# Optimization experiments

Hardware: AMD Instinct MI355X
Metric: run time of the kernel (lower is better)

## Reference

```python
"""Hybrid bidirectional encoder trunk: DEPTH layers of parallel head groups.

Each layer: RMSNorm -> one combined input projection whose columns are split among
three head groups (A: grouped-query attention with per-head RMS-normalised q/k and
2-D axial rotary over the token grid; B: multi-head latent attention with low-rank
compressed q/kv and a decoupled axial-rotary key shared across heads; C: differential
attention with learned lambda and symmetric ALiBi) -> concatenation over head groups
-> one output projection -> residual add; then RMSNorm -> gated MLP with a centred
depthwise width-3 convolution between up-projection and activation -> residual add.
A final RMSNorm closes the trunk.

Input  x: (BATCH, SEQ, D_MODEL) float32; per-layer weights stacked on a leading DEPTH axis.
Output   : (BATCH, SEQ, D_MODEL).
"""
import math
import jax, jax.numpy as jnp
from jax import lax
import numpy as np

D_MODEL = 1024
BATCH = 8
SEQ = 4096
DEPTH = 2

GRID_W = 64
Q_BLOCK = 128
HEAD_DIM = 64
N_HEADS_A = 8
N_KV_A = 2
N_HEADS_B = 4
MLA_Q_RANK = 192
MLA_KV_RANK = 128
MLA_NOPE = 64
MLA_ROPE = 32
MLA_V = 64
N_HEADS_C = 4
DIFF_QK = 32
DIFF_V = 64
D_FF = 2816
CONV_W = 3
ROPE_BASE = 10000.0
EPS = 1e-6
A_WIDTH = N_HEADS_A * HEAD_DIM + 2 * N_KV_A * HEAD_DIM
B_WIDTH = MLA_Q_RANK + MLA_KV_RANK + MLA_ROPE
C_WIDTH = 2 * N_HEADS_C * 2 * DIFF_QK + N_HEADS_C * DIFF_V
IN_WIDTH = A_WIDTH + B_WIDTH + C_WIDTH
MIX_WIDTH = N_HEADS_A * HEAD_DIM + N_HEADS_B * MLA_V + N_HEADS_C * DIFF_V


def rmsnorm(x, g):
    xf = x.astype(jnp.float32)
    y = xf * lax.rsqrt(jnp.mean(xf * xf, axis=-1, keepdims=True) + EPS)
    return (y * g.astype(jnp.float32)).astype(x.dtype)


def softmax_f32(logits, scale, dtype):
    return jax.nn.softmax(logits.astype(jnp.float32) * scale, axis=-1).astype(dtype)


def axial_rope_tables(rows, cols, dim):
    nf = dim // 4
    inv = ROPE_BASE ** (-jnp.arange(nf, dtype=jnp.float32) / nf)
    ar = rows.astype(jnp.float32)[:, None] * inv
    ac = cols.astype(jnp.float32)[:, None] * inv
    return (jnp.cos(ar), jnp.sin(ar), jnp.cos(ac), jnp.sin(ac))


def _rotate(v, c, s):
    h = v.shape[-1] // 2
    v1, v2 = v[..., :h], v[..., h:]
    return jnp.concatenate([v1 * c - v2 * s, v2 * c + v1 * s], axis=-1)


def apply_axial_rope(x, tabs):
    S = x.shape[1]
    shp = (S,) + (1,) * (x.ndim - 3) + (-1,)
    cr, sr, cc, sc = [t.reshape(shp) for t in tabs]
    xf = x.astype(jnp.float32)
    half = x.shape[-1] // 2
    out = jnp.concatenate([_rotate(xf[..., :half], cr, sr), _rotate(xf[..., half:], cc, sc)], axis=-1)
    return out.astype(x.dtype)


def to_blocks(x):
    B, S = x.shape[:2]
    return jnp.moveaxis(x.reshape((B, S // Q_BLOCK, Q_BLOCK) + x.shape[2:]), 1, 0)


def from_blocks(o):
    nb, B, blk = o.shape[:3]
    return jnp.moveaxis(o, 0, 1).reshape((B, nb * blk) + o.shape[3:])


def gqa_axial_mixer(qa, ka, va, q_gain, k_gain, tabs):
    B, S, _ = qa.shape
    G = N_HEADS_A // N_KV_A
    q = apply_axial_rope(rmsnorm(qa.reshape(B, S, N_HEADS_A, HEAD_DIM), q_gain), tabs)
    k = apply_axial_rope(rmsnorm(ka.reshape(B, S, N_KV_A, HEAD_DIM), k_gain), tabs)
    v = va.reshape(B, S, N_KV_A, HEAD_DIM)
    scale = HEAD_DIM ** -0.5

    def block(qb):
        qg = qb.reshape(qb.shape[0], Q_BLOCK, N_KV_A, G, HEAD_DIM)
        logits = jnp.einsum('bqkgd,bskd->bkgqs', qg, k)
        p = softmax_f32(logits, scale, v.dtype)
        o = jnp.einsum('bkgqs,bskd->bqkgd', p, v)
        return o.reshape(qb.shape[0], Q_BLOCK, N_HEADS_A * HEAD_DIM)

    return from_blocks(lax.map(block, to_blocks(q)))


def mla_mixer(cq, ckv, kr, q_gain, w_uq, kv_gain, w_ukv, tabs):
    B, S, _ = cq.shape
    q = (rmsnorm(cq, q_gain) @ w_uq).reshape(B, S, N_HEADS_B, MLA_NOPE + MLA_ROPE)
    qn = q[..., :MLA_NOPE]
    qr = apply_axial_rope(q[..., MLA_NOPE:], tabs)
    kv = (rmsnorm(ckv, kv_gain) @ w_ukv).reshape(B, S, N_HEADS_B, MLA_NOPE + MLA_V)
    kn, v = kv[..., :MLA_NOPE], kv[..., MLA_NOPE:]
    kr = apply_axial_rope(kr, tabs)
    scale = (MLA_NOPE + MLA_ROPE) ** -0.5

    def block(args):
        qnb, qrb = args
        logits = jnp.einsum('bqhd,bshd->bhqs', qnb, kn) + jnp.einsum('bqhr,bsr->bhqs', qrb, kr)
        p = softmax_f32(logits, scale, v.dtype)
        return jnp.einsum('bhqs,bshe->bqhe', p, v)

    o = from_blocks(lax.map(block, (to_blocks(qn), to_blocks(qr))))
    return o.reshape(B, S, N_HEADS_B * MLA_V)


def diff_alibi_mixer(qc, kc, vc, lq1, lk1, lq2, lk2, subln, lam_init, pos):
    B, S, _ = qc.shape
    q = qc.reshape(B, S, N_HEADS_C, 2, DIFF_QK)
    k = kc.reshape(B, S, N_HEADS_C, 2, DIFF_QK)
    v = vc.reshape(B, S, N_HEADS_C, DIFF_V)
    f32 = jnp.float32
    lam = (jnp.exp(jnp.sum(lq1.astype(f32) * lk1.astype(f32)))
           - jnp.exp(jnp.sum(lq2.astype(f32) * lk2.astype(f32))) + lam_init)
    slopes = 2.0 ** (-8.0 * jnp.arange(1, N_HEADS_C + 1, dtype=f32) / N_HEADS_C)
    scale = DIFF_QK ** -0.5

    def block(args):
        qb, qp = args
        logits = jnp.einsum('bqhid,bshid->bhiqs', qb, k).astype(f32) * scale
        bias = -slopes[:, None, None, None] * jnp.abs(qp[:, None] - pos[None, :])[None, None]
        p = jax.nn.softmax(logits + bias, axis=-1)
        a = (p[:, :, 0] - lam * p[:, :, 1]).astype(v.dtype)
        return jnp.einsum('bhqs,bshe->bqhe', a, v)

    o = from_blocks(lax.map(block, (to_blocks(q), pos.reshape(S // Q_BLOCK, Q_BLOCK))))
    o = rmsnorm(o, subln) * (1.0 - lam_init)
    return o.reshape(B, S, N_HEADS_C * DIFF_V)


def conv_gated_mlp(h, w_up, conv_w, conv_b, w_down):
    u = h @ w_up
    up = jnp.pad(u, ((0, 0), (1, 1), (0, 0)))
    u = up[:, :-2] * conv_w[0] + up[:, 1:-1] * conv_w[1] + up[:, 2:] * conv_w[2] + conv_b
    g, val = u[..., :D_FF], u[..., D_FF:]
    return (jax.nn.silu(g) * val) @ w_down


def setup_inputs(seed: int = 0) -> dict:
    key = jax.random.key(seed)
    ks = jax.random.split(key, 21)

    def nrm(k, shape, scale):
        return scale * jax.random.normal(k, shape, jnp.float32)

    def gain(k, shape):
        return 1.0 + 0.02 * jax.random.normal(k, shape, jnp.float32)

    L = DEPTH
    return dict(
        x=jax.random.normal(ks[0], (BATCH, SEQ, D_MODEL), jnp.float32),
        norm_attn=gain(ks[1], (L, D_MODEL)),
        w_in=nrm(ks[2], (L, D_MODEL, IN_WIDTH), D_MODEL ** -0.5),
        q_norm_a=gain(ks[3], (L, HEAD_DIM)),
        k_norm_a=gain(ks[4], (L, HEAD_DIM)),
        q_a_norm_b=gain(ks[5], (L, MLA_Q_RANK)),
        w_uq_b=nrm(ks[6], (L, MLA_Q_RANK, N_HEADS_B * (MLA_NOPE + MLA_ROPE)), MLA_Q_RANK ** -0.5),
        kv_a_norm_b=gain(ks[7], (L, MLA_KV_RANK)),
        w_ukv_b=nrm(ks[8], (L, MLA_KV_RANK, N_HEADS_B * (MLA_NOPE + MLA_V)), MLA_KV_RANK ** -0.5),
        lambda_q1_c=nrm(ks[9], (L, DIFF_QK), 0.1),
        lambda_k1_c=nrm(ks[10], (L, DIFF_QK), 0.1),
        lambda_q2_c=nrm(ks[11], (L, DIFF_QK), 0.1),
        lambda_k2_c=nrm(ks[12], (L, DIFF_QK), 0.1),
        subln_c=gain(ks[13], (L, DIFF_V)),
        w_out=nrm(ks[14], (L, MIX_WIDTH, D_MODEL), MIX_WIDTH ** -0.5),
        norm_ffn=gain(ks[15], (L, D_MODEL)),
        w_up=nrm(ks[16], (L, D_MODEL, 2 * D_FF), D_MODEL ** -0.5),
        conv_w=nrm(ks[17], (L, CONV_W, 2 * D_FF), CONV_W ** -0.5),
        conv_b=nrm(ks[18], (L, 2 * D_FF), 0.01),
        w_down=nrm(ks[19], (L, D_FF, D_MODEL), D_FF ** -0.5),
        final_norm=gain(ks[20], (D_MODEL,)),
    )


def reference(x, norm_attn, w_in, q_norm_a, k_norm_a, q_a_norm_b, w_uq_b, kv_a_norm_b, w_ukv_b,
              lambda_q1_c, lambda_k1_c, lambda_q2_c, lambda_k2_c, subln_c, w_out,
              norm_ffn, w_up, conv_w, conv_b, w_down, final_norm):
    B, S, _ = x.shape
    ROWS = S // GRID_W
    rows = jnp.repeat(jnp.arange(ROWS, dtype=jnp.int32), GRID_W)
    cols = jnp.tile(jnp.arange(GRID_W, dtype=jnp.int32), ROWS)
    tabs_a = axial_rope_tables(rows, cols, HEAD_DIM)
    tabs_b = axial_rope_tables(rows, cols, MLA_ROPE)
    pos = jnp.arange(S, dtype=jnp.float32)
    sizes = [N_HEADS_A * HEAD_DIM, N_KV_A * HEAD_DIM, N_KV_A * HEAD_DIM,
             MLA_Q_RANK, MLA_KV_RANK, MLA_ROPE,
             N_HEADS_C * 2 * DIFF_QK, N_HEADS_C * 2 * DIFF_QK, N_HEADS_C * DIFF_V]
    splits = [int(c) for c in np.cumsum(sizes)[:-1]]

    for l in range(DEPTH):
        lam_init = 0.8 - 0.6 * math.exp(-0.3 * l)
        h = rmsnorm(x, norm_attn[l])
        z = h @ w_in[l]
        qa, ka, va, cq, ckv, kr, qc, kc, vc = jnp.split(z, splits, axis=-1)
        o_a = gqa_axial_mixer(qa, ka, va, q_norm_a[l], k_norm_a[l], tabs_a)
        o_b = mla_mixer(cq, ckv, kr, q_a_norm_b[l], w_uq_b[l], kv_a_norm_b[l], w_ukv_b[l], tabs_b)
        o_c = diff_alibi_mixer(qc, kc, vc, lambda_q1_c[l], lambda_k1_c[l], lambda_q2_c[l],
                               lambda_k2_c[l], subln_c[l], lam_init, pos)
        x = x + jnp.concatenate([o_a, o_b, o_c], axis=-1) @ w_out[l]
        h = rmsnorm(x, norm_ffn[l])
        x = x + conv_gated_mlp(h, w_up[l], conv_w[l], conv_b[l], w_down[l])

    return rmsnorm(x, final_norm)
```

## Files before the change

kernel.hip:

```cpp
#include <hip/hip_runtime.h>
#include <hip/hip_cooperative_groups.h>
#include <stdint.h>
#include <math.h>
#include <stdio.h>
namespace cg = cooperative_groups;

typedef unsigned short bf16_t;
typedef short bf16x8 __attribute__((ext_vector_type(8)));
typedef short s16x4 __attribute__((ext_vector_type(4)));
typedef float f32x4 __attribute__((ext_vector_type(4)));
typedef float f32x16 __attribute__((ext_vector_type(16)));
typedef unsigned u32x4 __attribute__((ext_vector_type(4)));
typedef unsigned u32x2 __attribute__((ext_vector_type(2)));
typedef __bf16 bf2_t __attribute__((ext_vector_type(2)));
typedef float f32x2 __attribute__((ext_vector_type(2)));
#define DI __device__ __forceinline__

constexpr int M_TOK = 32768, SEQ = 4096, DM = 1024, INW = 1888, INWP = 2048, DFF = 2816, DFF2 = 5632;
constexpr float EPS = 1e-6f;
constexpr float LOG2E = 1.4426950408889634f;
constexpr int NTHR = 512, NWAVE = NTHR / 64;
constexpr int XLD = 1024 + 64, ALD = DFF + 64;

constexpr size_t SZ_WIN = (size_t)2 * INWP * XLD * 2, SZ_WUQ = (size_t)2 * 512 * 192 * 2, SZ_WUKV = (size_t)2 * 512 * 128 * 2,
                 SZ_WOUT = (size_t)2 * 1024 * XLD * 2, SZ_WUP = (size_t)2 * DFF2 * XLD * 2, SZ_WDN = (size_t)2 * 1024 * ALD * 2;
constexpr size_t OFF_WIN = 0, OFF_WUQ = OFF_WIN + SZ_WIN, OFF_WUKV = OFF_WUQ + SZ_WUQ, OFF_WOUT = OFF_WUKV + SZ_WUKV,
                 OFF_WUP = OFF_WOUT + SZ_WOUT, OFF_WDN = OFF_WUP + SZ_WUP, OFF_TAB = OFF_WDN + SZ_WDN, OFF_XB = OFF_TAB + 16384;
constexpr size_t OFF_SSX = OFF_XB + (size_t)M_TOK * XLD * 2, OFF_SSCQ = OFF_SSX + (size_t)M_TOK * 16 * 4, OFF_SSCKV = OFF_SSCQ + (size_t)M_TOK * 4 * 4,
                 OFF_BIG = OFF_SSCKV + (size_t)M_TOK * 2 * 4;
constexpr size_t OFF_QA = OFF_BIG, OFF_KA = OFF_QA + (size_t)M_TOK * 512 * 2,
                 OFF_VA = OFF_KA + (size_t)M_TOK * 128 * 2, OFF_CQ = OFF_VA + (size_t)M_TOK * 128 * 2, OFF_CKV = OFF_CQ + (size_t)M_TOK * 192 * 2,
                 OFF_QB = OFF_CKV + (size_t)M_TOK * 128 * 2, OFF_KB = OFF_QB + (size_t)M_TOK * 384 * 2, OFF_VB = OFF_KB + (size_t)M_TOK * 384 * 2,
                 OFF_QC = OFF_VB + (size_t)M_TOK * 256 * 2, OFF_KC = OFF_QC + (size_t)M_TOK * 256 * 2, OFF_VC = OFF_KC + (size_t)M_TOK * 256 * 2,
                 OFF_MIX = OFF_VC + (size_t)M_TOK * 256 * 2, OFF_END1 = OFF_MIX + (size_t)M_TOK * XLD * 2;
constexpr size_t OFF_ACT = OFF_BIG, OFF_END2 = OFF_ACT + (size_t)M_TOK * ALD * 2;
constexpr size_t OFF_BAR = ((OFF_END1 > OFF_END2 ? OFF_END1 : OFF_END2) + 255) & ~(size_t)255;
static_assert(OFF_BAR + 16384 <= (size_t)512 * 1024 * 1024, "workspace");

struct Params {
    const float *x, *norm_attn, *w_in, *qn_a, *kn_a, *qan_b, *w_uq, *kvn_b, *w_ukv, *lq1, *lk1, *lq2, *lk2, *subln, *w_out, *norm_ffn, *w_up,
        *conv_w, *conv_b, *w_down, *final_norm;
    float* out;
    unsigned char* ws;
};

DI unsigned pk2(float a, float b) { f32x2 v = {a, b}; bf2_t r = __builtin_convertvector(v, bf2_t); return __builtin_bit_cast(unsigned, r); }
DI void unpack8(u32x4 r, float* v) {
    v[0] = __uint_as_float(r.x << 16); v[1] = __uint_as_float(r.x & 0xffff0000u);
    v[2] = __uint_as_float(r.y << 16); v[3] = __uint_as_float(r.y & 0xffff0000u);
    v[4] = __uint_as_float(r.z << 16); v[5] = __uint_as_float(r.z & 0xffff0000u);
    v[6] = __uint_as_float(r.w << 16); v[7] = __uint_as_float(r.w & 0xffff0000u);
}
DI u32x4 pack8(const float* v) { u32x4 r; r.x = pk2(v[0], v[1]); r.y = pk2(v[2], v[3]); r.z = pk2(v[4], v[5]); r.w = pk2(v[6], v[7]); return r; }
DI int tid_opaque(int wv) { int t; asm volatile("v_mbcnt_lo_u32_b32 %0, -1, 0\n\tv_mbcnt_hi_u32_b32 %0, -1, %0" : "=v"(t)); return t | (wv << 6); }
DI int bid_opaque() { int b = blockIdx.x; asm volatile("" : "+s"(b)); return b; }
DI float shflx(float v, int mask, int lane) { return __int_as_float(__builtin_amdgcn_ds_bpermute((lane ^ mask) << 2, __float_as_int(v))); }
DI float wave_sum(float v, int lane) {
#pragma unroll
    for (int o = 32; o >= 1; o >>= 1) v += shflx(v, o, lane);
    return v;
}

template <bool UPPERM>
DI void prep_weight(const float* __restrict__ W, const float* __restrict__ gain, bf16_t* __restrict__ Wt, int ldw, int K, int N, int Npad, int gtid, int gthreads) {
    const int total = Npad * (K / 8);
    for (int idx = gtid; idx < total; idx += gthreads) {
        const int n = idx % Npad, kc = idx / Npad;
        int ns = n;
        if (UPPERM) { const int j = n >> 8, r = n & 255; ns = (r < 128) ? (128 * j + r) : (DFF + 128 * j + r - 128); }
        float v[8];
#pragma unroll
        for (int j = 0; j < 8; ++j) { const int k = kc * 8 + j; v[j] = (n < N) ? W[(size_t)k * N + ns] * (gain ? gain[k] : 1.0f) : 0.f; }
        *(u32x4*)(Wt + (size_t)n * ldw + kc * 8) = pack8(v);
    }
}

DI void convert_x(const float* X, bf16_t* XB, float* SSX, int wv) {
    const int tid_ = tid_opaque(wv);
    const int lane = tid_ & 63, gw = bid_opaque() * NWAVE + (tid_ >> 6), nw = gridDim.x * NWAVE;
    for (int row = gw; row < M_TOK; row += nw) {
        const f32x4* xr = (const f32x4*)(X + (size_t)row * 1024);
        float ss = 0.f;
#pragma unroll
        for (int i = 0; i < 4; ++i) {
            const f32x4 v = xr[lane + 64 * i];
            ss += v[0] * v[0] + v[1] * v[1] + v[2] * v[2] + v[3] * v[3];
            u32x2 w; w.x = pk2(v[0], v[1]); w.y = pk2(v[2], v[3]);
            *(u32x2*)(XB + (size_t)row * XLD + (lane + 64 * i) * 4) = w;
        }
        ss = wave_sum(ss, lane);
        if (lane < 16) SSX[(size_t)row * 16 + lane] = (lane == 0) ? ss : 0.f;
    }
}
DI void final_norm(const bf16_t* XB, float* Out, const float* __restrict__ g, const float* SSX, int wv) {
    const int tid_ = tid_opaque(wv);
    const int lane = tid_ & 63, gw = bid_opaque() * NWAVE + (tid_ >> 6), nw = gridDim.x * NWAVE;
    for (int row = gw; row < M_TOK; row += nw) {
        float ss = (lane < 16) ? SSX[(size_t)row * 16 + lane] : 0.f;
        ss = wave_sum(ss, lane);
        const float rstd = rsqrtf(ss * (1.0f / 1024.0f) + EPS);
        f32x4* orow = (f32x4*)(Out + (size_t)row * 1024);
#pragma unroll
        for (int i = 0; i < 4; ++i) {
            const u32x2 w = *(const u32x2*)(XB + (size_t)row * XLD + (lane + 64 * i) * 4);
            f32x4 r; r[0] = __uint_as_float(w.x << 16); r[1] = __uint_as_float(w.x & 0xffff0000u); r[2] = __uint_as_float(w.y << 16); r[3] = __uint_as_float(w.y & 0xffff0000u);
            const f32x4 gv = ((const f32x4*)g)[lane + 64 * i];
            orow[lane + 64 * i] = r * rstd * gv;
        }
    }
}
DI float row_rstd(const float* ssx, int m) {
    const f32x4* pp = (const f32x4*)(ssx + (size_t)m * 16);
    const f32x4 a = (pp[0] + pp[1]) + (pp[2] + pp[3]);
    return rsqrtf(((a[0] + a[1]) + (a[2] + a[3])) * (1.0f / 1024.0f) + EPS);
}

constexpr int GSTR = 128, GOP = 256 * GSTR;
constexpr int SMEM_BYTES = 4 * GOP;
constexpr int SMEM_CONV = 256 * 132 * 4;
constexpr int SMEM_TOTAL = SMEM_CONV > SMEM_BYTES ? SMEM_CONV : SMEM_BYTES;

DI void gemm_mainloop(const bf16_t* __restrict__ Ab, const unsigned (&aoff)[4], const bool (&av)[4], const bf16_t* __restrict__ Bb, unsigned boff, int ldb, int nk, unsigned char* smem, f32x4 (&acc)[8][4], int tid) {
    const int lane = tid & 63, wid = tid >> 6, wr = wid >> 2, wc = wid & 3;
    const int lrow = tid >> 3, lc = tid & 7;
    u32x4 ra[4], rb[4];
#pragma unroll
    for (int i = 0; i < 8; ++i)
#pragma unroll
        for (int j = 0; j < 4; ++j) acc[i][j] = (f32x4){0.f, 0.f, 0.f, 0.f};
    const u32x4 zero4 = {0u, 0u, 0u, 0u};
#define G_LOAD(KT) { _Pragma("unroll") for (int i = 0; i < 4; ++i) { const u32x4 t_ = *(const u32x4*)((const unsigned char*)Ab + (size_t)(aoff[i] + (unsigned)((KT) * 128))); ra[i] = av[i] ? t_ : zero4; rb[i] = *(const u32x4*)((const unsigned char*)Bb + (size_t)(boff + (unsigned)(i * 128 * ldb) + (unsigned)((KT) * 128))); } }
#define G_WRITE(BUF) { int so_ = (BUF) * 2 * GOP + wboff; asm volatile("" : "+v"(so_)); unsigned char* wb_ = smem + so_; _Pragma("unroll") for (int i = 0; i < 4; ++i) { *(u32x4*)(wb_ + i * 64 * GSTR) = ra[i]; *(u32x4*)(wb_ + GOP + i * 64 * GSTR) = rb[i]; } }
    const int wboff = lrow * GSTR + ((lc ^ (lrow & 7)) << 4);
    const int foff = (lane & 15) * GSTR;
    const int fsw[2] = {(((lane >> 4)) ^ (lane & 7)) << 4, (((lane >> 4) + 4) ^ (lane & 7)) << 4};
    G_LOAD(0);
    G_WRITE(0);
    __syncthreads();
    for (int kt = 0; kt < nk; ++kt) {
        { const int kl = (kt + 1 < nk) ? kt + 1 : nk - 1; G_LOAD(kl); }
        const unsigned char* sa = smem + (kt & 1) * 2 * GOP + wr * 128 * GSTR + foff;
        const unsigned char* sb = smem + (kt & 1) * 2 * GOP + GOP + wc * 64 * GSTR + foff;
        int so_ = ((kt + 1) & 1) * 2 * GOP + wboff; asm volatile("" : "+v"(so_));
        unsigned char* wb_ = smem + so_;
#pragma unroll
        for (int kk = 0; kk < 2; ++kk) {
            bf16x8 af[8], bfr[4];
#pragma unroll
            for (int i = 0; i < 4; ++i) bfr[i] = *(const bf16x8*)(sb + i * 16 * GSTR + fsw[kk]);
#pragma unroll
            for (int i = 0; i < 8; ++i) af[i] = *(const bf16x8*)(sa + i * 16 * GSTR + fsw[kk]);
#pragma unroll
            for (int mi = 0; mi < 8; ++mi) {
#pragma unroll
                for (int ni = 0; ni < 4; ++ni) acc[mi][ni] = __builtin_amdgcn_mfma_f32_16x16x32_bf16(bfr[ni], af[mi], acc[mi][ni], 0, 0, 0);
                if (kk == 1) { if (mi < 4) *(u32x4*)(wb_ + mi * 64 * GSTR) = ra[mi]; else *(u32x4*)(wb_ + GOP + (mi - 4) * 64 * GSTR) = rb[mi - 4]; }
            }
        }
        __builtin_amdgcn_sched_group_barrier(0x008, 32, 0);
#pragma unroll
        for (int g = 0; g < 8; ++g) { __builtin_amdgcn_sched_group_barrier(0x008, 4, 0); __builtin_amdgcn_sched_group_barrier(0x200, 1, 0); }
        __syncthreads();
    }
#undef G_LOAD
#undef G_WRITE
}

template <class Epi>
DI void gemm_tile(const bf16_t* __restrict__ A, int lda, const bf16_t* __restrict__ Bt, int ldb, int K, int m0, int n0, unsigned char* smem, const Epi& epi, int wv) {
    const int tid = tid_opaque(wv), lane = tid & 63, wid = tid >> 6, wr = wid >> 2, wc = wid & 3;
    const int lrow = tid >> 3, lc = tid & 7;
    unsigned aoff[4];
    const bool av[4] = {true, true, true, true};
#pragma unroll
    for (int i = 0; i < 4; ++i) aoff[i] = (unsigned)((lrow + 64 * i) * lda + lc * 8) * 2u;
    const unsigned boff = (unsigned)(lrow * ldb + lc * 8) * 2u;
    f32x4 acc[8][4];
    gemm_mainloop(A + (size_t)m0 * lda, aoff, av, Bt + (size_t)n0 * ldb, boff, ldb, K / 64, smem, acc, tid);
    epi(acc, m0 + wr * 128, n0 + wc * 64, lane);
}

template <class Epi>
DI void gemm_phase(const bf16_t* A, int lda, const bf16_t* Bt, int ldb, int K, int Mrows, int Ncols, unsigned char* smem, const Epi& epi, int wv) {
    const int nN = Ncols / 256, nM = Mrows / 256;
    const int bid = bid_opaque(), G = gridDim.x;
    const int xcd = bid & 7, lb = bid >> 3, nlb = G >> 3, mper = nM >> 3, nloc = mper * nN;
    for (int j = lb; j < nloc; j += nlb) {
        const int g = j / (4 * nN), rem = j - g * 4 * nN;
        const int mt = xcd * mper + g * 4 + (rem & 3), nt = rem >> 2;
        gemm_tile(A, lda, Bt, ldb, K, mt * 256, nt * 256, smem, epi, wv);
    }
}

DI float dot4(f32x4 a) { return (a[0] * a[0] + a[1] * a[1]) + (a[2] * a[2] + a[3] * a[3]); }
DI void st4bf(bf16_t* dst, f32x4 v) { u32x2 w; w.x = pk2(v[0], v[1]); w.y = pk2(v[2], v[3]); *(u32x2*)dst = w; }

template <bool XIN_F32>
struct EpiResid2 {
    const float* Xin; bf16_t* XB; float* SSX;
    DI void operator()(const f32x4 (&acc)[8][4], int mb, int nb, int lane) const {
        const int q = lane >> 4;
#pragma unroll
// ... 82 lines not shown
                        const int pos = (n16 >= 1104) ? (s & 63) : (s >> 6);
                        const float* tc = tab + 2048 + pos * 8 + (q & 1) * 4;
                        const f32x4 c = *(const f32x4*)tc, sn = *(const f32x4*)(tc + 512);
                        const f32x4 o = (q < 2) ? (v * c - pr * sn) : (v * c + pr * sn);
#pragma unroll
                        for (int hh = 0; hh < 4; ++hh) st4bf(KB + ((size_t)(b * 4 + hh) * SEQ + s) * 96 + 64 + (n16 - 1088) + q * 4, o);
                    } else if (n16 < 1376) { const int c = n16 - 1120 + q * 4; st4bf(QC + ((size_t)(b * 4 + (c >> 6)) * SEQ + s) * 64 + (c & 63), v * qsC); }
                    else if (n16 < 1632) { const int c = n16 - 1376 + q * 4; st4bf(KC + ((size_t)(b * 4 + (c >> 6)) * SEQ + s) * 64 + (c & 63), v); }
                    else if (n16 < 1888) { const int c = n16 - 1632 + q * 4; st4bf(VC + ((size_t)(b * 4 + (c >> 6)) * SEQ + s) * 64 + (c & 63), v); }
                }
                if (sq) {
                    ss += shflx(ss, 16, lane); ss += shflx(ss, 32, lane);
                    if (q == 0) { if (nb < 960) sscq[(size_t)m * 4 + ((nb - 768) >> 6)] = ss; else ssckv[(size_t)m * 2 + ((nb - 960) >> 6)] = ss; }
                }
            }
        }
    }
};
struct EpiMlaQ {
    bf16_t* QB; const float* tab; const float* sscq; float qscale;
    DI void operator()(const f32x4 (&acc)[8][4], int mb, int nb, int lane) const {
#pragma unroll
        for (int mi = 0; mi < 8; ++mi) {
            const int m = mb + mi * 16 + (lane & 15), q = lane >> 4, b = m >> 12, s = m & 4095;
            const f32x4 sp = *(const f32x4*)(sscq + (size_t)m * 4);
            const float rs = rsqrtf((sp[0] + sp[1] + sp[2]) * (1.0f / 192.0f) + EPS) * qscale;
#pragma unroll
            for (int ni = 0; ni < 4; ++ni) {
                const int nt = nb + ni * 16;
                if (nt >= 384) continue;
                const int head = nt / 96, dt = nt - head * 96;
                f32x4 v = acc[mi][ni] * rs;
                f32x4 pr;
#pragma unroll
                for (int i = 0; i < 4; ++i) pr[i] = shflx(v[i], 32, lane);
                if (dt >= 64) {
                    const int pos = (dt >= 80) ? (s & 63) : (s >> 6);
                    const float* tc = tab + 2048 + pos * 8 + (q & 1) * 4;
                    const f32x4 c = *(const f32x4*)tc, sn = *(const f32x4*)(tc + 512);
                    v = (q < 2) ? (v * c - pr * sn) : (v * c + pr * sn);
                }
                st4bf(QB + ((size_t)(b * 4 + head) * SEQ + s) * 96 + dt + q * 4, v);
            }
        }
    }
};
struct EpiMlaKV {
    bf16_t* KB; bf16_t* VB; const float* ssckv;
    DI void operator()(const f32x4 (&acc)[8][4], int mb, int nb, int lane) const {
#pragma unroll
        for (int mi = 0; mi < 8; ++mi) {
            const int m = mb + mi * 16 + (lane & 15), b = m >> 12, s = m & 4095;
            const f32x2 sp = *(const f32x2*)(ssckv + (size_t)m * 2);
            const float rs = rsqrtf((sp[0] + sp[1]) * (1.0f / 128.0f) + EPS);
#pragma unroll
            for (int ni = 0; ni < 4; ++ni) {
                const int n = nb + ni * 16 + (lane >> 4) * 4;
                const int head = n >> 7, d = n & 127;
                const size_t rowi = (size_t)(b * 4 + head) * SEQ + s;
                if (d < 64) st4bf(KB + rowi * 96 + d, acc[mi][ni] * rs);
                else st4bf(VB + rowi * 64 + (d - 64), acc[mi][ni] * rs);
            }
        }
    }
};

DI void up_conv_tile(const bf16_t* __restrict__ XB, const bf16_t* __restrict__ Wt, const float* __restrict__ ssx, const float* __restrict__ cw, const float* __restrict__ cb,
                     bf16_t* __restrict__ ACT, int b, int jt, int nt, unsigned char* smem, int wv) {
    const int tid = tid_opaque(wv), lane = tid & 63, wid = tid >> 6, wr = wid >> 2, wc = wid & 3;
    const int lrow = tid >> 3, lc = tid & 7;
    const int tbase = jt * 254 - 1;
    unsigned aoff[4];
    bool av[4];
#pragma unroll
    for (int i = 0; i < 4; ++i) {
        const int tl = tbase + lrow + 64 * i;
        av[i] = (unsigned)tl < 4096u;
        const int tc = tl < 0 ? 0 : (tl > 4095 ? 4095 : tl);
        aoff[i] = (unsigned)(tc * XLD + lc * 8) * 2u;
    }
    const unsigned boff = (unsigned)(lrow * XLD + lc * 8) * 2u;
    f32x4 acc[8][4];
    gemm_mainloop(XB + (size_t)b * SEQ * XLD, aoff, av, Wt + (size_t)nt * 256 * XLD, boff, XLD, 16, smem, acc, tid);
    float* T = (float*)smem;
    const int q = lane >> 4, ml = lane & 15;
    float rs[8];
#pragma unroll
    for (int mi = 0; mi < 8; ++mi) {
        const int tl = tbase + wr * 128 + mi * 16 + ml;
        const int tc = tl < 0 ? 0 : (tl > 4095 ? 4095 : tl);
        rs[mi] = row_rstd(ssx, b * SEQ + tc);
    }
#pragma unroll
    for (int h = 0; h < 2; ++h) {
        if ((wc & 1) == h) {
#pragma unroll
            for (int mi = 0; mi < 8; ++mi)
#pragma unroll
                for (int ni = 0; ni < 4; ++ni) *(f32x4*)(T + (wr * 128 + mi * 16 + ml) * 132 + (wc >> 1) * 64 + ni * 16 + q * 4) = acc[mi][ni] * rs[mi];
        }
        __syncthreads();
        {
            const int cq = tid & 15, rg = tid >> 4, ch = nt * 128 + h * 64 + cq * 4;
            const f32x4 wg0 = *(const f32x4*)(cw + ch), wg1 = *(const f32x4*)(cw + DFF2 + ch), wg2 = *(const f32x4*)(cw + 2 * DFF2 + ch), bg = *(const f32x4*)(cb + ch);
            const f32x4 wv0 = *(const f32x4*)(cw + DFF + ch), wv1 = *(const f32x4*)(cw + DFF2 + DFF + ch), wv2 = *(const f32x4*)(cw + 2 * DFF2 + DFF + ch), bv = *(const f32x4*)(cb + DFF + ch);
            const int r0 = rg * 8, rm = r0 > 0 ? r0 - 1 : 0;
            f32x4 gm = *(const f32x4*)(T + rm * 132 + cq * 4), vm = *(const f32x4*)(T + rm * 132 + 64 + cq * 4);
            f32x4 g0 = *(const f32x4*)(T + r0 * 132 + cq * 4), v0 = *(const f32x4*)(T + r0 * 132 + 64 + cq * 4);
#pragma unroll
            for (int rr = 0; rr < 8; ++rr) {
                const int r = r0 + rr, rp = r < 255 ? r + 1 : 255;
                const f32x4 gp = *(const f32x4*)(T + rp * 132 + cq * 4), vp = *(const f32x4*)(T + rp * 132 + 64 + cq * 4);
                const f32x4 gg = wg0 * gm + wg1 * g0 + wg2 * gp + bg;
                const f32x4 vv = wv0 * vm + wv1 * v0 + wv2 * vp + bv;
                f32x4 o;
#pragma unroll
                for (int e = 0; e < 4; ++e) o[e] = gg[e] * __builtin_amdgcn_rcpf(1.0f + __builtin_amdgcn_exp2f(-LOG2E * gg[e])) * vv[e];
                const int tl = tbase + r;
                if (r >= 1 && r <= 254 && tl <= 4095) st4bf(ACT + ((size_t)b * SEQ + tl) * ALD + ch, o);
                gm = g0; g0 = gp; vm = v0; v0 = vp;
            }
        }
        __syncthreads();
    }
}
DI void up_conv_phase(const bf16_t* XB, const bf16_t* Wt, const float* ssx, const float* cw, const float* cb, bf16_t* ACT, unsigned char* smem, int wv) {
    constexpr int NT = DFF / 128, MT = 17;
    const int bid = bid_opaque(), G = gridDim.x;
    const int xcd = bid & 7, lb = bid >> 3, nlb = G >> 3, nloc = MT * NT, full = (MT / 4) * 4 * NT, gs = MT - (MT / 4) * 4;
    for (int j = lb; j < nloc; j += nlb) {
        int jt, nt;
        if (j < full) { const int g = j / (4 * NT), rem = j - g * 4 * NT; jt = g * 4 + (rem & 3); nt = rem >> 2; }
        else { const int j2 = j - full; jt = (MT / 4) * 4 + j2 % gs; nt = j2 / gs; }
        up_conv_tile(XB, Wt, ssx, cw, cb, ACT, xcd, jt, nt, smem, wv);
    }
}

constexpr int ATT_STAGE = 64 * 208 + 8192;

template <int DQK, bool DIFF>
DI void attn_tile(const unsigned char* cur, int kt, f32x16 (&O)[DIFF ? 2 : 1][2], float (&mrun)[DIFF ? 2 : 1], float (&lsum)[DIFF ? 2 : 1], const bf16x8 (&qf)[DIFF ? 2 : 1][DIFF ? 2 : DQK / 16],
               int kfo, int vfo0, int vfo1, float qpos, float slope2, int h) {
    constexpr int NQT = DIFF ? 2 : 1, KS = DIFF ? 2 : DQK / 16, KSTR = DQK * 2 + 16;
        bf16x8 kfr[2][KS], vfr[2][2][2];
#pragma unroll
        for (int kh = 0; kh < 2; ++kh)
#pragma unroll
            for (int ks = 0; ks < KS; ++ks) kfr[kh][ks] = *(const bf16x8*)(cur + kfo + kh * 32 * KSTR + (ks * 16) * 2);
        if (!DIFF) {
#pragma unroll
            for (int kh = 0; kh < 2; ++kh)
#pragma unroll
                for (int s2 = 0; s2 < 2; ++s2)
#pragma unroll
                    for (int d = 0; d < 2; ++d) {
                        const unsigned char* va = cur + (d ? vfo1 : vfo0) + (kh * 32 + 16 * s2) * 128;
                        const s16x4 lo = __builtin_amdgcn_ds_read_tr16_b64_v4i16((__attribute__((address_space(3))) s16x4*)(va));
                        const s16x4 hi = __builtin_amdgcn_ds_read_tr16_b64_v4i16((__attribute__((address_space(3))) s16x4*)(va + 8 * 128));
                        vfr[kh][s2][d] = __builtin_shufflevector(lo, hi, 0, 1, 2, 3, 4, 5, 6, 7);
                    }
        }
        __builtin_amdgcn_sched_barrier(0);
#pragma unroll
        for (int qt = 0; qt < NQT; ++qt) {
            bf16x8 pf[2][2];
            f32x16 S[2];
#pragma unroll
            for (int kh = 0; kh < 2; ++kh) {
#pragma unroll
                for (int i = 0; i < 16; ++i) S[kh][i] = 0.f;
#pragma unroll
                for (int ks = 0; ks < KS; ++ks) S[kh] = __builtin_amdgcn_mfma_f32_32x32x16_bf16(kfr[kh][ks], qf[qt][ks], S[kh], 0, 0, 0);
            }
            if (DIFF && qt == 0) {
#pragma unroll
                for (int kh = 0; kh < 2; ++kh)
#pragma unroll
                    for (int ks = 0; ks < KS; ++ks) kfr[kh][ks] = *(const bf16x8*)(cur + kfo + kh * 32 * KSTR + (32 + ks * 16) * 2);
            }
            if (DIFF) {
                const float d0 = qpos - (float)(kt * 64 + 4 * h);
#pragma unroll
                for (int kh = 0; kh < 2; ++kh)
#pragma unroll
                    for (int i = 0; i < 16; ++i) S[kh][i] -= slope2 * fabsf(d0 - (float)(kh * 32 + (i & 3) + 8 * (i >> 2)));
            }
            float mx = __builtin_elementwise_maximum(S[0][0], S[1][0]);
#pragma unroll
            for (int i = 1; i < 16; ++i) mx = __builtin_elementwise_maximum(mx, __builtin_elementwise_maximum(S[0][i], S[1][i]));
            { const auto sw = __builtin_amdgcn_permlane32_swap(__float_as_uint(mx), __float_as_uint(mx), false, false); mx = __builtin_elementwise_maximum(__uint_as_float(sw[0]), __uint_as_float(sw[1])); }
            const float rel = mx - mrun[qt];
            const bool need = (rel > 8.0f) || (kt == 0 && rel < -8.0f);
            if (__builtin_amdgcn_ballot_w64(need) != 0ull) {
                const float delta = need ? rel : 0.f;
                const float alpha = (kt == 0) ? 1.0f : __builtin_amdgcn_exp2f(-delta);
                mrun[qt] += delta;
                lsum[qt] *= alpha;
#pragma unroll
                for (int d = 0; d < 2; ++d)
#pragma unroll
                    for (int i = 0; i < 16; ++i) O[qt][d][i] *= alpha;
            }
            float ps = 0.f;
            if (__builtin_amdgcn_ballot_w64(mrun[qt] != 0.f) != 0ull) {
#pragma unroll
                for (int kh = 0; kh < 2; ++kh)
#pragma unroll
// ... 123 lines not shown
        }
}

DI void attn_phase(const Params& p, int layer, float lam_init, float outmul, unsigned char* smem, int wv) {
    unsigned char* ws = p.ws;
    const bf16_t *QA = (const bf16_t*)(ws + OFF_QA), *KA = (const bf16_t*)(ws + OFF_KA), *VA = (const bf16_t*)(ws + OFF_VA), *QB = (const bf16_t*)(ws + OFF_QB),
                 *KB = (const bf16_t*)(ws + OFF_KB), *VB = (const bf16_t*)(ws + OFF_VB), *QC = (const bf16_t*)(ws + OFF_QC), *KC = (const bf16_t*)(ws + OFF_KC),
                 *VC = (const bf16_t*)(ws + OFF_VC);
    bf16_t* MIX = (bf16_t*)(ws + OFF_MIX);
    float s1 = 0.f, s2 = 0.f;
    for (int j = 0; j < 32; ++j) { s1 += p.lq1[layer * 32 + j] * p.lk1[layer * 32 + j]; s2 += p.lq2[layer * 32 + j] * p.lk2[layer * 32 + j]; }
    const float lam = __int_as_float(__builtin_amdgcn_readfirstlane(__float_as_int(expf(s1) - expf(s2) + lam_init)));
    for (int v = bid_opaque(); v < 2048; v += gridDim.x) {
        const int base = v & ~255, i = v & 255, j = i >> 3;
        const int u = base + ((i & 7) * 2 + (j >> 4)) * 16 + (j & 15);
        if (u < 512) {
            const int qb = u & 15, hh = (u >> 4) & 3, b = u >> 6;
            const size_t ro = (size_t)(b * 4 + hh) * SEQ * 64;
            const float slope2 = __int_as_float(__builtin_amdgcn_readfirstlane(__float_as_int(exp2f(-2.0f * (float)(hh + 1)) * LOG2E)));
            attn_unit<64, true>(QC + ro, KC + ro, VC + ro, qb * 256, MIX + (size_t)b * SEQ * XLD + 768 + hh * 64, slope2, lam, outmul,
                                p.subln + layer * 64, smem, wv);
        } else if (u < 1024) {
            const int w = u - 512, qb = w & 15, hh = (w >> 4) & 3, b = w >> 6;
            const size_t rq = (size_t)(b * 4 + hh) * SEQ;
            attn_unit<96, false>(QB + rq * 96, KB + rq * 96, VB + rq * 64, qb * 256, MIX + (size_t)b * SEQ * XLD + 512 + hh * 64, 0.f, 0.f, 0.f, nullptr, smem, wv);
        } else {
            const int w = u - 1024, qb = w & 15, hh = (w >> 4) & 7, b = w >> 7;
            const size_t rq = (size_t)(b * 8 + hh) * SEQ, rk = (size_t)(b * 2 + (hh >> 2)) * SEQ;
            attn_unit<64, false>(QA + rq * 64, KA + rk * 64, VA + rk * 64, qb * 256, MIX + (size_t)b * SEQ * XLD + hh * 64, 0.f, 0.f, 0.f, nullptr, smem, wv);
        }
    }
}

#define GB_XCNT(j) (64 * (j))
#define GB_XSUB(j) (1024 + 64 * (j))
#define GB_XGEN(j) (2048 + 64 * (j))
#define GB_TOP 3072
#define GB_TOPGEN 3136
constexpr int GB_WORDS = 3200;
DI unsigned gb_ld(unsigned* p) { return __hip_atomic_load(p, __ATOMIC_RELAXED, __HIP_MEMORY_SCOPE_AGENT); }
DI unsigned gb_add(unsigned* p) { return __hip_atomic_fetch_add(p, 1u, __ATOMIC_RELAXED, __HIP_MEMORY_SCOPE_AGENT); }
DI unsigned gb_xcc() { return (unsigned)__builtin_amdgcn_s_getreg((3 << 11) | 20) & 0xFu; }
#define GB_SPIN(cond) { unsigned sp_ = 0; while (cond) { __builtin_amdgcn_s_sleep(1); if (++sp_ > (1u << 24)) break; } }
DI void grid_bar(unsigned* bar, unsigned x, unsigned nloc, unsigned nx, unsigned& ep, int wv) {
    asm volatile("s_waitcnt vmcnt(0)" ::: "memory");
    __syncthreads();
    asm volatile("" : "+s"(nloc), "+s"(nx), "+s"(x));
    unsigned epl = ep; asm volatile("" : "+s"(epl));
    if (tid_opaque(wv) == 0) {
        const unsigned old = gb_add(&bar[GB_XSUB(x)]);
        if (old + 1u == (epl + 1u) * nloc) {
            __builtin_amdgcn_fence(__ATOMIC_RELEASE, "agent");
            asm volatile("s_waitcnt vmcnt(0)" ::: "memory");
            const unsigned og = gb_add(&bar[GB_TOP]);
            if (og + 1u == (epl + 1u) * nx) gb_add(&bar[GB_TOPGEN]);
            else GB_SPIN(gb_ld(&bar[GB_TOPGEN]) == epl);
            __builtin_amdgcn_fence(__ATOMIC_ACQUIRE, "agent");
            gb_add(&bar[GB_XGEN(x)]);
            asm volatile("s_waitcnt vmcnt(0)" ::: "memory");
        } else {
            GB_SPIN(gb_ld(&bar[GB_XGEN(x)]) == epl);
            __builtin_amdgcn_fence(__ATOMIC_ACQUIRE, "agent");
            asm volatile("s_waitcnt vmcnt(0)" ::: "memory");
        }
    }
    ep += 1u;
    __syncthreads();
}

__global__ void __launch_bounds__(NTHR, 2) mega(Params p) {
    extern __shared__ __attribute__((aligned(16))) unsigned char smem[];
    cg::grid_group grid = cg::this_grid();
    unsigned char* ws = p.ws;
    const int gtid = blockIdx.x * NTHR + threadIdx.x, gthreads = gridDim.x * NTHR;
    const int wv = __builtin_amdgcn_readfirstlane((int)(threadIdx.x >> 6));
    bf16_t* XB = (bf16_t*)(ws + OFF_XB);
    float* SSX = (float*)(ws + OFF_SSX);
    float* tab = (float*)(ws + OFF_TAB);

    unsigned* bar = (unsigned*)(ws + OFF_BAR);
    const unsigned myx = gb_xcc();
    if (threadIdx.x == 0) gb_add(&bar[GB_XCNT(myx)]);
    for (int l = 0; l < 2; ++l) {
        prep_weight<false>(p.w_in + (size_t)l * 1024 * INW, p.norm_attn + l * 1024, (bf16_t*)(ws + OFF_WIN) + (size_t)l * INWP * XLD, XLD, 1024, INW, INWP, gtid, gthreads);
        prep_weight<false>(p.w_uq + (size_t)l * 192 * 384, p.qan_b + l * 192, (bf16_t*)(ws + OFF_WUQ) + (size_t)l * 512 * 192, 192, 192, 384, 512, gtid, gthreads);
        prep_weight<false>(p.w_ukv + (size_t)l * 128 * 512, p.kvn_b + l * 128, (bf16_t*)(ws + OFF_WUKV) + (size_t)l * 512 * 128, 128, 128, 512, 512, gtid, gthreads);
        prep_weight<false>(p.w_out + (size_t)l * 1024 * 1024, nullptr, (bf16_t*)(ws + OFF_WOUT) + (size_t)l * 1024 * XLD, XLD, 1024, 1024, 1024, gtid, gthreads);
        prep_weight<true>(p.w_up + (size_t)l * 1024 * DFF2, p.norm_ffn + l * 1024, (bf16_t*)(ws + OFF_WUP) + (size_t)l * DFF2 * XLD, XLD, 1024, DFF2, DFF2, gtid, gthreads);
        prep_weight<false>(p.w_down + (size_t)l * DFF * 1024, nullptr, (bf16_t*)(ws + OFF_WDN) + (size_t)l * 1024 * ALD, ALD, DFF, 1024, 1024, gtid, gthreads);
    }
    for (int idx = gtid; idx < 1024 + 512; idx += gthreads) {
        if (idx < 1024) { const int pos = idx >> 4, f = idx & 15; const float ang = (float)pos * powf(10000.0f, -(float)f / 16.0f); tab[idx] = cosf(ang); tab[1024 + idx] = sinf(ang); }
        else { const int k = idx - 1024, pos = k >> 3, f = k & 7; const float ang = (float)pos * powf(10000.0f, -(float)f / 8.0f); tab[2048 + k] = cosf(ang); tab[2560 + k] = sinf(ang); }
    }
    convert_x(p.x, XB, SSX, wv);
    grid.sync();

    unsigned nloc = 1u, nx = 0u, ep = 0u;
    for (unsigned j = 0; j < 16; ++j) { const unsigned c = gb_ld(&bar[GB_XCNT(j)]); nx += (c > 0u) ? 1u : 0u; nloc = (j == myx) ? c : nloc; }
    nloc = __builtin_amdgcn_readfirstlane(nloc > 0u ? nloc : 1u); nx = __builtin_amdgcn_readfirstlane(nx > 0u ? nx : 1u);
    for (int l = 0; l < 2; ++l) {
        const float lam_init = __int_as_float(__builtin_amdgcn_readfirstlane(__float_as_int((l == 0) ? 0.2f : 0.35550906759096984f)));
        gemm_phase(XB, XLD, (const bf16_t*)(ws + OFF_WIN) + (size_t)l * INWP * XLD, XLD, 1024, M_TOK, INWP, smem,
                   EpiInProj{SSX, tab, p.qn_a + l * 64, p.kn_a + l * 64, (bf16_t*)(ws + OFF_QA), (bf16_t*)(ws + OFF_KA), (bf16_t*)(ws + OFF_VA), (bf16_t*)(ws + OFF_CQ),
                             (bf16_t*)(ws + OFF_CKV), (bf16_t*)(ws + OFF_KB), (bf16_t*)(ws + OFF_QC), (bf16_t*)(ws + OFF_KC), (bf16_t*)(ws + OFF_VC),
                             (float*)(ws + OFF_SSCQ), (float*)(ws + OFF_SSCKV)}, wv);
        grid_bar(bar, myx, nloc, nx, ep, wv);
        gemm_phase((const bf16_t*)(ws + OFF_CQ), 192, (const bf16_t*)(ws + OFF_WUQ) + (size_t)l * 512 * 192, 192, 192, M_TOK, 512, smem,
                   EpiMlaQ{(bf16_t*)(ws + OFF_QB), tab, (const float*)(ws + OFF_SSCQ), 0.10206207261596575f * LOG2E}, wv);
        gemm_phase((const bf16_t*)(ws + OFF_CKV), 128, (const bf16_t*)(ws + OFF_WUKV) + (size_t)l * 512 * 128, 128, 128, M_TOK, 512, smem,
                   EpiMlaKV{(bf16_t*)(ws + OFF_KB), (bf16_t*)(ws + OFF_VB), (const float*)(ws + OFF_SSCKV)}, wv);
        grid_bar(bar, myx, nloc, nx, ep, wv);
        attn_phase(p, l, lam_init, __int_as_float(__builtin_amdgcn_readfirstlane(__float_as_int((l == 0) ? 0.8f : 0.64449093240903016f))), smem, wv);
        grid_bar(bar, myx, nloc, nx, ep, wv);
        if (l == 0) gemm_phase((const bf16_t*)(ws + OFF_MIX), XLD, (const bf16_t*)(ws + OFF_WOUT) + (size_t)l * 1024 * XLD, XLD, 1024, M_TOK, 1024, smem, EpiResid2<true>{p.x, XB, SSX}, wv);
        else gemm_phase((const bf16_t*)(ws + OFF_MIX), XLD, (const bf16_t*)(ws + OFF_WOUT) + (size_t)l * 1024 * XLD, XLD, 1024, M_TOK, 1024, smem, EpiResid2<false>{nullptr, XB, SSX}, wv);
        grid_bar(bar, myx, nloc, nx, ep, wv);
        up_conv_phase(XB, (const bf16_t*)(ws + OFF_WUP) + (size_t)l * DFF2 * XLD, SSX, p.conv_w + (size_t)l * 3 * DFF2, p.conv_b + (size_t)l * DFF2, (bf16_t*)(ws + OFF_ACT), smem, wv);
        grid_bar(bar, myx, nloc, nx, ep, wv);
        gemm_phase((const bf16_t*)(ws + OFF_ACT), ALD, (const bf16_t*)(ws + OFF_WDN) + (size_t)l * 1024 * ALD, ALD, DFF, M_TOK, 1024, smem, EpiResid2<false>{nullptr, XB, SSX}, wv);
        grid_bar(bar, myx, nloc, nx, ep, wv);
    }
    final_norm(XB, p.out, p.final_norm, SSX, wv);
}

extern "C" void kernel_launch(void* const* d_in, const int* in_sizes, int n_in, void* d_out, int out_size, void* d_ws, size_t ws_size, hipStream_t stream) {
    static int grid_blocks = 0;
    if (!grid_blocks) {
        int dev = 0, cus = 0, per_cu = 0;
        hipGetDevice(&dev);
        hipDeviceGetAttribute(&cus, hipDeviceAttributeMultiprocessorCount, dev);
        hipFuncSetAttribute((const void*)mega, hipFuncAttributeMaxDynamicSharedMemorySize, SMEM_TOTAL);
        hipOccupancyMaxActiveBlocksPerMultiprocessor(&per_cu, mega, NTHR, SMEM_TOTAL);
        if (per_cu > 1) per_cu = 1;
        if (per_cu < 1) per_cu = 1;
        grid_blocks = (cus * per_cu) & ~7;
    }
    Params p{};
    const float** pp = (const float**)&p;
    for (int i = 0; i < 21; ++i) pp[i] = (const float*)d_in[i];
    p.out = (float*)d_out;
    p.ws = (unsigned char*)d_ws;
    hipMemsetAsync((unsigned char*)d_ws + OFF_BAR, 0, GB_WORDS * 4, stream);
    void* args[] = {&p};
    hipError_t e = hipLaunchCooperativeKernel((void*)mega, dim3(grid_blocks), dim3(NTHR), args, SMEM_TOTAL, stream);
    if (e != hipSuccess) fprintf(stderr, "cooperative launch failed: %s (grid %d)\n", hipGetErrorString(e), grid_blocks);
}
```

Baseline: 4.470 ms.

## Tile weight prep transpose through LDS and stage conv epilogue in bf16

Weight conversion now transposes 64x64 tiles through shared memory so global reads of the fp32 weights are coalesced along N instead of strided along K. The up-projection conv epilogue stages the normalized tile once as bf16 in LDS covering both gate and value halves, replacing two fp32 half-passes with extra barriers. This cuts LDS traffic and synchronisation, but rounds pre-conv activations to bf16, which slightly changes numerics.

```diff
diff --git a/kernel.hip b/kernel.hip
--- a/kernel.hip
+++ b/kernel.hip
@@ -62,16 +62,28 @@
 }
 
 template <bool UPPERM>
-DI void prep_weight(const float* __restrict__ W, const float* __restrict__ gain, bf16_t* __restrict__ Wt, int ldw, int K, int N, int Npad, int gtid, int gthreads) {
-    const int total = Npad * (K / 8);
-    for (int idx = gtid; idx < total; idx += gthreads) {
-        const int n = idx % Npad, kc = idx / Npad;
-        int ns = n;
-        if (UPPERM) { const int j = n >> 8, r = n & 255; ns = (r < 128) ? (128 * j + r) : (DFF + 128 * j + r - 128); }
-        float v[8];
-#pragma unroll
-        for (int j = 0; j < 8; ++j) { const int k = kc * 8 + j; v[j] = (n < N) ? W[(size_t)k * N + ns] * (gain ? gain[k] : 1.0f) : 0.f; }
-        *(u32x4*)(Wt + (size_t)n * ldw + kc * 8) = pack8(v);
+DI void prep_weight(const float* __restrict__ W, const float* __restrict__ gain, bf16_t* __restrict__ Wt, int ldw, int K, int N, int Npad, unsigned char* smem, int wv) {
+    bf16_t* Ts = (bf16_t*)smem;
+    const int tid = tid_opaque(wv);
+    const int nkt = K / 64, ntile = (Npad / 64) * nkt;
+    for (int t = bid_opaque(); t < ntile; t += gridDim.x) {
+        const int n0 = (t / nkt) * 64, k0 = (t % nkt) * 64;
+        int ns0 = n0;
+        if (UPPERM) { const int j = n0 >> 8, r = n0 & 255; ns0 = (r < 128) ? (128 * j + r) : (DFF + 128 * j + r - 128); }
+        const int kr = tid >> 4, nc = (tid & 15) * 4;
+#pragma unroll
+        for (int hh = 0; hh < 2; ++hh) {
+            const int k = k0 + kr + 32 * hh;
+            const float gk = gain ? gain[k] : 1.0f;
+#pragma unroll
+            for (int e = 0; e < 4; ++e) {
+                const float v = (n0 + nc + e < N) ? W[(size_t)k * N + ns0 + nc + e] * gk : 0.f;
+                Ts[(nc + e) * 72 + kr + 32 * hh] = (bf16_t)(pk2(v, 0.f) & 0xffffu);
+            }
+        }
+        __syncthreads();
+        { const int n = tid >> 3, kc = tid & 7; *(u32x4*)(Wt + (size_t)(n0 + n) * ldw + k0 + kc * 8) = *(const u32x4*)(Ts + n * 72 + kc * 8); }
+        __syncthreads();
     }
 }
 
@@ -117,7 +129,7 @@
 
 constexpr int GSTR = 128, GOP = 256 * GSTR;
 constexpr int SMEM_BYTES = 4 * GOP;
-constexpr int SMEM_CONV = 256 * 132 * 4;
+constexpr int SMEM_CONV = 256 * 264 * 2;
 constexpr int SMEM_TOTAL = SMEM_CONV > SMEM_BYTES ? SMEM_CONV : SMEM_BYTES;
 
 DI void gemm_mainloop(const bf16_t* __restrict__ Ab, const unsigned (&aoff)[4], const bool (&av)[4], const bf16_t* __restrict__ Bb, unsigned boff, int ldb, int nk, unsigned char* smem, f32x4 (&acc)[8][4], int tid) {
@@ -366,47 +378,44 @@
     const unsigned boff = (unsigned)(lrow * XLD + lc * 8) * 2u;
     f32x4 acc[8][4];
     gemm_mainloop(XB + (size_t)b * SEQ * XLD, aoff, av, Wt + (size_t)nt * 256 * XLD, boff, XLD, 16, smem, acc, tid);
-    float* T = (float*)smem;
-    const int q = lane >> 4, ml = lane & 15;
-    float rs[8];
-#pragma unroll
-    for (int mi = 0; mi < 8; ++mi) {
-        const int tl = tbase + wr * 128 + mi * 16 + ml;
-        const int tc = tl < 0 ? 0 : (tl > 4095 ? 4095 : tl);
-        rs[mi] = row_rstd(ssx, b * SEQ + tc);
-    }
-#pragma unroll
-    for (int h = 0; h < 2; ++h) {
-        if ((wc & 1) == h) {
-#pragma unroll
-            for (int mi = 0; mi < 8; ++mi)
-#pragma unroll
-                for (int ni = 0; ni < 4; ++ni) *(f32x4*)(T + (wr * 128 + mi * 16 + ml) * 132 + (wc >> 1) * 64 + ni * 16 + q * 4) = acc[mi][ni] * rs[mi];
-        }
-        __syncthreads();
-        {
-            const int cq = tid & 15, rg = tid >> 4, ch = nt * 128 + h * 64 + cq * 4;
-            const f32x4 wg0 = *(const f32x4*)(cw + ch), wg1 = *(const f32x4*)(cw + DFF2 + ch), wg2 = *(const f32x4*)(cw + 2 * DFF2 + ch), bg = *(const f32x4*)(cb + ch);
-            const f32x4 wv0 = *(const f32x4*)(cw + DFF + ch), wv1 = *(const f32x4*)(cw + DFF2 + DFF + ch), wv2 = *(const f32x4*)(cw + 2 * DFF2 + DFF + ch), bv = *(const f32x4*)(cb + DFF + ch);
-            const int r0 = rg * 8, rm = r0 > 0 ? r0 - 1 : 0;
-            f32x4 gm = *(const f32x4*)(T + rm * 132 + cq * 4), vm = *(const f32x4*)(T + rm * 132 + 64 + cq * 4);
-            f32x4 g0 = *(const f32x4*)(T + r0 * 132 + cq * 4), v0 = *(const f32x4*)(T + r0 * 132 + 64 + cq * 4);
-#pragma unroll
-            for (int rr = 0; rr < 8; ++rr) {
-                const int r = r0 + rr, rp = r < 255 ? r + 1 : 255;
-                const f32x4 gp = *(const f32x4*)(T + rp * 132 + cq * 4), vp = *(const f32x4*)(T + rp * 132 + 64 + cq * 4);
-                const f32x4 gg = wg0 * gm + wg1 * g0 + wg2 * gp + bg;
-                const f32x4 vv = wv0 * vm + wv1 * v0 + wv2 * vp + bv;
-                f32x4 o;
-#pragma unroll
-                for (int e = 0; e < 4; ++e) o[e] = gg[e] * __builtin_amdgcn_rcpf(1.0f + __builtin_amdgcn_exp2f(-LOG2E * gg[e])) * vv[e];
-                const int tl = tbase + r;
-                if (r >= 1 && r <= 254 && tl <= 4095) st4bf(ACT + ((size_t)b * SEQ + tl) * ALD + ch, o);
-                gm = g0; g0 = gp; vm = v0; v0 = vp;
-            }
-        }
-        __syncthreads();
-    }
+    bf16_t* T = (bf16_t*)smem;
+    constexpr int TLD = 264;
+    {
+        const int q = lane >> 4, ml = lane & 15;
+#pragma unroll
+        for (int mi = 0; mi < 8; ++mi) {
+            const int il = wr * 128 + mi * 16 + ml, tl = tbase + il;
+            const int tc = tl < 0 ? 0 : (tl > 4095 ? 4095 : tl);
+            const float rs = row_rstd(ssx, b * SEQ + tc);
+#pragma unroll
+            for (int ni = 0; ni < 4; ++ni) st4bf(T + il * TLD + wc * 64 + ni * 16 + q * 4, acc[mi][ni] * rs);
+        }
+    }
+    __syncthreads();
+    {
+        const int cq = tid & 31, rg = tid >> 5, ch = nt * 128 + cq * 4;
+        const f32x4 wg0 = *(const f32x4*)(cw + ch), wg1 = *(const f32x4*)(cw + DFF2 + ch), wg2 = *(const f32x4*)(cw + 2 * DFF2 + ch), bg = *(const f32x4*)(cb + ch);
+        const f32x4 wv0 = *(const f32x4*)(cw + DFF + ch), wv1 = *(const f32x4*)(cw + DFF2 + DFF + ch), wv2 = *(const f32x4*)(cw + 2 * DFF2 + DFF + ch), bv = *(const f32x4*)(cb + DFF + ch);
+#define LD4(R, C) ({ const u32x2 w_ = *(const u32x2*)(T + (R) * TLD + (C)); f32x4 r_; r_[0] = __uint_as_float(w_.x << 16); r_[1] = __uint_as_float(w_.x & 0xffff0000u); r_[2] = __uint_as_float(w_.y << 16); r_[3] = __uint_as_float(w_.y & 0xffff0000u); r_; })
+        const int r0 = rg * 16, rm = r0 > 0 ? r0 - 1 : 0;
+        f32x4 gm = LD4(rm, cq * 4), vm = LD4(rm, 128 + cq * 4);
+        f32x4 g0 = LD4(r0, cq * 4), v0 = LD4(r0, 128 + cq * 4);
+#pragma unroll
+        for (int rr = 0; rr < 16; ++rr) {
+            const int r = r0 + rr, rp = r < 255 ? r + 1 : 255;
+            const f32x4 gp = LD4(rp, cq * 4), vp = LD4(rp, 128 + cq * 4);
+            const f32x4 gg = wg0 * gm + wg1 * g0 + wg2 * gp + bg;
+            const f32x4 vv = wv0 * vm + wv1 * v0 + wv2 * vp + bv;
+            f32x4 o;
+#pragma unroll
+            for (int e = 0; e < 4; ++e) o[e] = gg[e] * __builtin_amdgcn_rcpf(1.0f + __builtin_amdgcn_exp2f(-LOG2E * gg[e])) * vv[e];
+            const int tl = tbase + r;
+            if (r >= 1 && r <= 254 && tl <= 4095) st4bf(ACT + ((size_t)b * SEQ + tl) * ALD + ch, o);
+            gm = g0; g0 = gp; vm = v0; v0 = vp;
+        }
+#undef LD4
+    }
+    __syncthreads();
 }
 DI void up_conv_phase(const bf16_t* XB, const bf16_t* Wt, const float* ssx, const float* cw, const float* cb, bf16_t* ACT, unsigned char* smem, int wv) {
     constexpr int NT = DFF / 128, MT = 17;
@@ -696,12 +705,12 @@
     const unsigned myx = gb_xcc();
     if (threadIdx.x == 0) gb_add(&bar[GB_XCNT(myx)]);
     for (int l = 0; l < 2; ++l) {
-        prep_weight<false>(p.w_in + (size_t)l * 1024 * INW, p.norm_attn + l * 1024, (bf16_t*)(ws + OFF_WIN) + (size_t)l * INWP * XLD, XLD, 1024, INW, INWP, gtid, gthreads);
-        prep_weight<false>(p.w_uq + (size_t)l * 192 * 384, p.qan_b + l * 192, (bf16_t*)(ws + OFF_WUQ) + (size_t)l * 512 * 192, 192, 192, 384, 512, gtid, gthreads);
-        prep_weight<false>(p.w_ukv + (size_t)l * 128 * 512, p.kvn_b + l * 128, (bf16_t*)(ws + OFF_WUKV) + (size_t)l * 512 * 128, 128, 128, 512, 512, gtid, gthreads);
-        prep_weight<false>(p.w_out + (size_t)l * 1024 * 1024, nullptr, (bf16_t*)(ws + OFF_WOUT) + (size_t)l * 1024 * XLD, XLD, 1024, 1024, 1024, gtid, gthreads);
-        prep_weight<true>(p.w_up + (size_t)l * 1024 * DFF2, p.norm_ffn + l * 1024, (bf16_t*)(ws + OFF_WUP) + (size_t)l * DFF2 * XLD, XLD, 1024, DFF2, DFF2, gtid, gthreads);
-        prep_weight<false>(p.w_down + (size_t)l * DFF * 1024, nullptr, (bf16_t*)(ws + OFF_WDN) + (size_t)l * 1024 * ALD, ALD, DFF, 1024, 1024, gtid, gthreads);
+        prep_weight<false>(p.w_in + (size_t)l * 1024 * INW, p.norm_attn + l * 1024, (bf16_t*)(ws + OFF_WIN) + (size_t)l * INWP * XLD, XLD, 1024, INW, INWP, smem, wv);
+        prep_weight<false>(p.w_uq + (size_t)l * 192 * 384, p.qan_b + l * 192, (bf16_t*)(ws + OFF_WUQ) + (size_t)l * 512 * 192, 192, 192, 384, 512, smem, wv);
+        prep_weight<false>(p.w_ukv + (size_t)l * 128 * 512, p.kvn_b + l * 128, (bf16_t*)(ws + OFF_WUKV) + (size_t)l * 512 * 128, 128, 128, 512, 512, smem, wv);
+        prep_weight<false>(p.w_out + (size_t)l * 1024 * 1024, nullptr, (bf16_t*)(ws + OFF_WOUT) + (size_t)l * 1024 * XLD, XLD, 1024, 1024, 1024, smem, wv);
+        prep_weight<true>(p.w_up + (size_t)l * 1024 * DFF2, p.norm_ffn + l * 1024, (bf16_t*)(ws + OFF_WUP) + (size_t)l * DFF2 * XLD, XLD, 1024, DFF2, DFF2, smem, wv);
+        prep_weight<false>(p.w_down + (size_t)l * DFF * 1024, nullptr, (bf16_t*)(ws + OFF_WDN) + (size_t)l * 1024 * ALD, ALD, DFF, 1024, 1024, smem, wv);
     }
     for (int idx = gtid; idx < 1024 + 512; idx += gthreads) {
         if (idx < 1024) { const int pos = idx >> 4, f = idx & 15; const float ang = (float)pos * powf(10000.0f, -(float)f / 16.0f); tab[idx] = cosf(ang); tab[1024 + idx] = sinf(ang); }
```

Result: no change. 4.392 ms (-1.7%).
